# Kernel optimization log

Measured on AMD Instinct MI355X. Metric: run time of the kernel, lower is better.

Reference implementation:

```python
import jax, jax.numpy as jnp
from jax import lax
import numpy as np

D_MODEL = 1024
BATCH = 4
SEQ = 4096
DEPTH = 2

PLE_DIM = 256
R_HEADS = 4
R_DK = 64
R_DV = 128
R_CHUNK = 128
ROPE_BASE = 10000.0
M_HEADS = 4
M_DK = 64
M_DV = 128
M_CHUNK = 64
M_CONV = 4
AB_MIX = R_HEADS * R_DV + M_HEADS * M_DV
AB_SIZES = (R_HEADS * R_DK, R_HEADS * R_DK, R_HEADS * R_DV, R_HEADS * R_DV,
            M_HEADS * M_DK, M_HEADS * M_DK, M_HEADS * M_DV, M_HEADS * M_DV,
            M_HEADS, M_HEADS)
AB_COLS = sum(AB_SIZES)
N_HEADS = 16
N_KV_GROUPS = 2
HEAD_DIM = 64
CMP_BLOCK = 32
CMP_STRIDE = 16
CMP_HIDDEN = 256
SLC_BLOCK = 64
N_SELECT = 16
WINDOW = 512
Q_BLOCK = 128
NSA_SIZES = (N_HEADS * HEAD_DIM,) + (N_KV_GROUPS * HEAD_DIM,) * 6 + (N_HEADS * 3,)
NSA_COLS = sum(NSA_SIZES)
D_FF = 2816
FFN_CONV = 3

NEG = -1e30
BIG = 1e30
EPS = 1e-6


def rms_norm(x, g):
    xf = x.astype(jnp.float32)
    y = xf * lax.rsqrt(jnp.mean(xf * xf, axis=-1, keepdims=True) + EPS)
    return (y * g.astype(jnp.float32)).astype(x.dtype)


def split_cols(z, sizes):
    return jnp.split(z, np.cumsum(sizes)[:-1].tolist(), axis=-1)


def causal_dwconv(x, w, b):
    K = w.shape[0]
    T = x.shape[1]
    xp = jnp.pad(x, ((0, 0), (K - 1, 0), (0, 0)))
    y = b
    for j in range(K):
        y = y + xp[:, j:j + T] * w[j]
    return y


def to_chunks(x, L):
    B, T = x.shape[:2]
    x = x.reshape((B, T // L, L) + x.shape[2:])
    return jnp.moveaxis(x, (1, 2), (0, 3))


def from_chunks(y):
    y = jnp.moveaxis(y, (0, 3), (1, 2))
    return y.reshape((y.shape[0], y.shape[1] * y.shape[2]) + y.shape[3:])


def rotary(x, pos):
    half = x.shape[-1] // 2
    inv = ROPE_BASE ** (-jnp.arange(half, dtype=jnp.float32) / half)
    ang = pos[:, None] * inv[None, :]
    cos = jnp.cos(ang)[:, None, :]
    sin = jnp.sin(ang)[:, None, :]
    x1, x2 = x[..., :half], x[..., half:]
    return jnp.concatenate([x1 * cos - x2 * sin, x1 * sin + x2 * cos], axis=-1)


def retention_chunkwise(q, k, v):
    B, T, H, DK = q.shape
    DV = v.shape[-1]
    L = R_CHUNK
    log_g = jnp.log1p(-jnp.exp2(-5.0 - jnp.arange(H, dtype=jnp.float32)))
    idx = jnp.arange(L, dtype=jnp.float32)
    diff = idx[:, None] - idx[None, :]
    causal = diff >= 0
    dmask = jnp.where(causal, jnp.exp(jnp.where(causal, diff, 0.0)[None] * log_g[:, None, None]), 0.0)
    q_dec = jnp.exp((idx + 1.0)[None, :] * log_g[:, None])
    k_dec = jnp.exp((L - 1.0 - idx)[None, :] * log_g[:, None])
    c_dec = jnp.exp(L * log_g)

    def step(R, xs):
        qc, kc, vc = xs
        s = jnp.einsum('bhld,bhmd->bhlm', qc, kc) * dmask
        o = (jnp.einsum('bhlm,bhme->bhle', s, vc)
             + jnp.einsum('bhld,bhde->bhle', qc, R) * q_dec[..., None])
        R = c_dec[:, None, None] * R + jnp.einsum('bhmd,bhme->bhde', kc * k_dec[..., None], vc)
        return R, o

    R0 = jnp.zeros((B, H, DK, DV), jnp.float32)
    _, o = lax.scan(step, R0, (to_chunks(q, L), to_chunks(k, L), to_chunks(v, L)))
    return from_chunks(o)


def mlstm_chunkwise(q, k, v, ig, lf):
    B, T, H, DK = q.shape
    DV = v.shape[-1]
    L = M_CHUNK
    causal = jnp.tril(jnp.ones((L, L), dtype=bool))

    def step(carry, xs):
        C, n, m = carry
        qc, kc, vc, ic, fc = xs
        b = jnp.cumsum(fc, axis=-1)
        dlog = jnp.where(causal, b[..., :, None] - b[..., None, :] + ic[..., None, :], NEG)
        inter = b + m[..., None]
        m_t = jnp.maximum(inter, jnp.max(dlog, axis=-1))
        s = jnp.einsum('bhld,bhsd->bhls', qc, kc) * jnp.exp(dlog - m_t[..., None])
        w_inter = jnp.exp(inter - m_t)
        num = (jnp.einsum('bhls,bhse->bhle', s, vc)
               + w_inter[..., None] * jnp.einsum('bhld,bhde->bhle', qc, C))
        den = jnp.sum(s, axis=-1) + w_inter * jnp.einsum('bhld,bhd->bhl', qc, n)
        h = num / jnp.maximum(jnp.abs(den), jnp.exp(-m_t))[..., None]
        b_last = b[..., -1]
        wlog = b_last[..., None] - b + ic
        m_new = jnp.maximum(b_last + m, jnp.max(wlog, axis=-1))
        decay = jnp.exp(b_last + m - m_new)
        wk = kc * jnp.exp(wlog - m_new[..., None])[..., None]
        C = decay[..., None, None] * C + jnp.einsum('bhsd,bhse->bhde', wk, vc)
        n = decay[..., None] * n + jnp.sum(wk, axis=2)
        return (C, n, m_new), h

    init = (jnp.zeros((B, H, DK, DV), jnp.float32), jnp.zeros((B, H, DK), jnp.float32),
            jnp.zeros((B, H), jnp.float32))
    xs = (to_chunks(q, L), to_chunks(k, L), to_chunks(v, L), to_chunks(ig, L), to_chunks(lf, L))
    _, h = lax.scan(step, init, xs)
    return from_chunks(h)


def ab_mixer(h, w_in, conv_w, conv_b, ret_g, ig_b, fg_b, m_g, w_out):
    B, T, _ = h.shape
    z = (h @ w_in).astype(jnp.float32)
    rq, rk, rv, rg, mq, mk, mv, mo, mi, mf = split_cols(z, AB_SIZES)
    pos = jnp.arange(T, dtype=jnp.float32)
    rq = rotary(rq.reshape(B, T, R_HEADS, R_DK), pos)
    rk = rotary(rk.reshape(B, T, R_HEADS, R_DK), pos) * (R_DK ** -0.5)
    ret = retention_chunkwise(rq, rk, rv.reshape(B, T, R_HEADS, R_DV))
    ret = rms_norm(ret, ret_g.reshape(R_HEADS, R_DV)).reshape(B, T, -1) * jax.nn.silu(rg)
    mqk = jax.nn.silu(causal_dwconv(jnp.concatenate([mq, mk], axis=-1), conv_w, conv_b))
    mq, mk = jnp.split(mqk, 2, axis=-1)
    hm = mlstm_chunkwise(mq.reshape(B, T, M_HEADS, M_DK) * (M_DK ** -0.5),
                         mk.reshape(B, T, M_HEADS, M_DK),
                         mv.reshape(B, T, M_HEADS, M_DV),
                         mi + ig_b,
                         jax.nn.log_sigmoid(mf + fg_b))
    mlstm = jax.nn.sigmoid(mo) * rms_norm(hm, m_g.reshape(M_HEADS, M_DV)).reshape(B, T, -1)
    y = jnp.concatenate([ret, mlstm], axis=-1) @ w_out
    return y.astype(h.dtype)


def nsa_mixer(h, w_in, q_g, k_g, pos_k, pos_v, w1k, w2k, w1v, w2v, gate_b, w_out):
    B, T, _ = h.shape
    G, HG, HD = N_KV_GROUPS, N_HEADS // N_KV_GROUPS, HEAD_DIM
    z = (h @ w_in).astype(jnp.float32)
    q, kc, vc, ks, vs, kw, vw, gt = split_cols(z, NSA_SIZES)
    q = rms_norm(q.reshape(B, T, G, HG, HD), q_g).transpose(0, 2, 3, 1, 4)

    def kv(t):
        return t.reshape(B, T, G, HD)

    nc = (T - CMP_BLOCK) // CMP_STRIDE + 1
    c_start = jnp.arange(nc) * CMP_STRIDE
    cidx = c_start[:, None] + jnp.arange(CMP_BLOCK)[None, :]

    def compress(t, pos, w1, w2):
        blk = kv(t)[:, cidx] + pos[:, None, :]
        blk = blk.transpose(0, 3, 1, 2, 4).reshape(B, G, nc, CMP_BLOCK * HD)
        return jax.nn.gelu(blk @ w1) @ w2

    kc = rms_norm(compress(kc, pos_k, w1k, w2k), k_g[0])
    vc = compress(vc, pos_v, w1v, w2v)
    ks = rms_norm(kv(ks), k_g[1]).transpose(0, 2, 1, 3)
    vs = kv(vs).transpose(0, 2, 1, 3)
    kw = rms_norm(kv(kw), k_g[2]).transpose(0, 2, 1, 3)
    vw = kv(vw).transpose(0, 2, 1, 3)
    ns = T // SLC_BLOCK
    n_sel = min(N_SELECT, ns)
    ks_blk = ks.reshape(B, G, ns, SLC_BLOCK, HD)
    vs_blk = vs.reshape(B, G, ns, SLC_BLOCK, HD)
    pad = ((0, 0), (0, 0), (WINDOW, 0), (0, 0))
    kw_pad = jnp.pad(kw, pad)
    vw_pad = jnp.pad(vw, pad)
    gates = jax.nn.sigmoid(gt.reshape(B, T, G, HG, 3) + gate_b.reshape(G, HG, 3)).transpose(0, 2, 3, 1, 4)
    cmp_end = c_start + CMP_BLOCK - 1
    sj = jnp.arange(ns)
    overlap = ((c_start[:, None] < (sj[None, :] + 1) * SLC_BLOCK)
               & (c_start[:, None] + CMP_BLOCK > sj[None, :] * SLC_BLOCK)).astype(jnp.float32)
    scale = HD ** -0.5
    bi = jnp.arange(B)[:, None, None, None]
    gi = jnp.arange(G)[None, :, None, None]

    def query_block(qb):
        t0 = qb * Q_BLOCK
        tpos = t0 + jnp.arange(Q_BLOCK)
        qq = lax.dynamic_slice_in_dim(q, t0, Q_BLOCK, axis=3)
        s = jnp.einsum('bghqd,bgnd->bghqn', qq, kc) * scale
        cvalid = cmp_end[None, :] <= tpos[:, None]
        p_c = jnp.where(cvalid, jax.nn.softmax(jnp.where(cvalid, s, NEG), axis=-1), 0.0)
        o_cmp = jnp.einsum('bghqn,bgnd->bghqd', p_c, vc)
        imp = jnp.einsum('bghqn,ns->bgqs', p_c, overlap)
        cur = tpos // SLC_BLOCK
        forced = (sj[None, :] == 0) | (sj[None, :] == cur[:, None]) | (sj[None, :] == cur[:, None] - 1)
        bvalid = sj[None, :] <= cur[:, None]
        score = jnp.where(forced, BIG, jnp.where(bvalid, imp, NEG))
        _, sel = lax.top_k(score, n_sel)
        kg = ks_blk[bi, gi, sel]
        vg = vs_blk[bi, gi, sel]
        kpos = sel[..., None] * SLC_BLOCK + jnp.arange(SLC_BLOCK)
        smask = (kpos <= tpos[:, None, None])[:, :, None]
        s = jnp.einsum('bghqd,bgqnkd->bghqnk', qq, kg) * scale
        s = jnp.where(smask, s, NEG).reshape(B, G, HG, Q_BLOCK, n_sel * SLC_BLOCK)
        p_s = jax.nn.softmax(s, axis=-1).reshape(B, G, HG, Q_BLOCK, n_sel, SLC_BLOCK)
        o_slc = jnp.einsum('bghqnk,bgqnkd->bghqd', p_s, vg)
        kwb = lax.dynamic_slice_in_dim(kw_pad, t0, WINDOW + Q_BLOCK, axis=2)
        vwb = lax.dynamic_slice_in_dim(vw_pad, t0, WINDOW + Q_BLOCK, axis=2)
        wpos = t0 - WINDOW + jnp.arange(WINDOW + Q_BLOCK)
        wmask = ((wpos[None, :] <= tpos[:, None]) & (wpos[None, :] > tpos[:, None] - WINDOW)
                 & (wpos[None, :] >= 0))
        s = jnp.einsum('bghqd,bgkd->bghqk', qq, kwb) * scale
        p_w = jax.nn.softmax(jnp.where(wmask, s, NEG), axis=-1)
        o_win = jnp.einsum('bghqk,bgkd->bghqd', p_w, vwb)
        g = lax.dynamic_slice_in_dim(gates, t0, Q_BLOCK, axis=3)
        return g[..., 0:1] * o_cmp + g[..., 1:2] * o_slc + g[..., 2:3] * o_win

    o = lax.map(query_block, jnp.arange(T // Q_BLOCK))
    o = o.transpose(1, 0, 4, 2, 3, 5).reshape(B, T, N_HEADS * HD)
    return (o @ w_out).astype(h.dtype)


def conv_ffn(h, w_up, conv_w, conv_b, w_down):
    a, b = jnp.split(h @ w_up, 2, axis=-1)
    a = causal_dwconv(a, conv_w, conv_b)
    return (jax.nn.gelu(a) * b) @ w_down

# ... rest of the reference not shown
```

## Files before the change

kernel.hip:

```cpp
#include <hip/hip_runtime.h>
#include <hip/hip_cooperative_groups.h>
#include <cstdio>
#include <type_traits>
namespace cg = cooperative_groups;

#define DI __device__ __forceinline__
typedef unsigned short u16;
typedef unsigned long long u64;
typedef __attribute__((ext_vector_type(8))) short bf16x8;
typedef __attribute__((ext_vector_type(16))) float f32x16;
typedef __attribute__((ext_vector_type(4))) unsigned u32x4;
typedef __attribute__((ext_vector_type(2))) unsigned u32x2;
#define MFMA(a, b, c) __builtin_amdgcn_mfma_f32_32x32x16_bf16((a), (b), (c), 0, 0, 0)

#ifndef USE_CG
#define USE_CG 0
#endif
#if USE_CG
#define GSYNC() grid.sync()
#else
#define GSYNC() ctr_barrier((unsigned*)(P.ws + O_BAR) + 4096 - 64, bar_gen)
#endif
#ifndef RESTRICT
#define RESTRICT 0
// ... 802 lines not shown
            const size_t rbase = (size_t)(m0 + wm * 64 + 4 * hh) * 1024 + n0 + wn * 64 + r;
            float rv[2][2][16];
#pragma unroll
            for (int mi = 0; mi < 2; ++mi)
#pragma unroll
                for (int ni = 0; ni < 2; ++ni)
#pragma unroll
                    for (int i = 0; i < 16; ++i) rv[mi][ni][i] = resid[rbase + (size_t)(mi * 32 + (i & 3) + 8 * (i >> 2)) * 1024 + ni * 32];
            float sqv[2][16];
#pragma unroll
            for (int mi = 0; mi < 2; ++mi)
#pragma unroll
                for (int i = 0; i < 16; ++i) {
                    float sq = 0.f;
#pragma unroll
                    for (int ni = 0; ni < 2; ++ni) {
                        const size_t o = rbase + (size_t)(mi * 32 + (i & 3) + 8 * (i >> 2)) * 1024 + ni * 32;
                        const float hv = rv[mi][ni][i] + scale * acc[mi][ni][i];
                        P.out[o] = hv;
                        if (hb_out) hb_out[o] = f2bf(hv);
                        sq += hv * hv;
                    }
                    sqv[mi][i] = sq;
                }
            if (ss_out) {
#pragma unroll
                for (int mi = 0; mi < 2; ++mi)
#pragma unroll
                    for (int i = 0; i < 16; ++i) {
                        const float s = red32(sqv[mi][i]);
                        if (r == 0) atomicAdd(ss_out + (m0 + wm * 64 + mi * 32 + crow(i, hh)), ss_fix(s));
                    }
            }
        }
    };
    auto ffn_up_phase = [&](int li, const u16* hb, const u64* ss_in, u64* sse, bool do_ss) __attribute__((always_inline)) {
        const u16* Wt = (const u16*)(ws + O_WUP + li * SZ_WUP);
        const u16* Wp = (const u16*)(ws + O_WPLE + li * SZ_WPLE);
        u16* ACT = (u16*)(ws + O_ACT);
        u16* ERAW = (u16*)(ws + O_ERAW);
        const float* cw = P.ffn_conv_w + li * 3 * 2816;
        const float* cb = P.ffn_conv_b + li * 2816;
        const float* pin = P.p + (size_t)li * MT * 256;
        u16* SA = (u16*)smem;
        u16* SB = SA + 128 * 66;
        for (int pass = 0; pass < 2; ++pass)
        for (int tile = blk; tile < (pass ? tile_bound(128, 8) : tile_bound(132, 44)); tile += nblk) {
            f32x16 acc[2][2];
            int mt, nt; if (!tile_decode(tile, pass ? 128 : 132, pass ? 8 : 44, mt, nt)) continue;
            if (pass == 0) {
                const int b = mt / 33, jt = mt % 33, tok0 = jt * 126 - 2, n0 = nt * 128;
                const u16* Ab = hb + (size_t)b * 4096 * DM;
                gemm_main<false>(acc, [&](int row) { int tk = tok0 + row; tk = tk < 0 ? 0 : (tk > 4095 ? 4095 : tk); return Ab + (size_t)tk * DM; }, 1, Wt, 1024, n0, 1024, As, Bs);
                __syncthreads();
#pragma unroll
                for (int mi = 0; mi < 2; ++mi)
#pragma unroll
                    for (int i = 0; i < 16; ++i) {
                        const int rl = wm * 64 + mi * 32 + crow(i, hh);
                        const int tok = tok0 + rl;
                        const int tkc = tok < 0 ? 0 : (tok > 4095 ? 4095 : tok);
                        const float rs = ss_rstd(ss_in[b * 4096 + tkc]);
#pragma unroll
                        for (int ni = 0; ni < 2; ++ni) {
                            float v = acc[mi][ni][i] * rs;
                            if (tok < 0) v = 0.f;
                            (wn == 0 ? SA : SB)[rl * 66 + ni * 32 + r] = f2bf(v);
                        }
                    }
                __syncthreads();
                for (int e = tid; e < 126 * 64; e += 256) {
                    const int rl = 2 + (e >> 6), cl = e & 63, tok = tok0 + rl;
                    if (tok < 4096) {
                        const int f = nt * 64 + cl;
                        const float a = cb[f] + cw[f] * bf2f(SA[(rl - 2) * 66 + cl]) + cw[2816 + f] * bf2f(SA[(rl - 1) * 66 + cl]) + cw[5632 + f] * bf2f(SA[rl * 66 + cl]);
                        ACT[((size_t)b * 4096 + tok) * 2816 + f] = f2bf(gelu_tanh(a) * bf2f(SB[rl * 66 + cl]));
                    }
                }
            } else {
                const int m0 = mt * 128, n0 = nt * 128;
                const float* Ab = pin + (size_t)m0 * 256;
                gemm_main<true>(acc, [&](int row) { return Ab + (size_t)row * 256; }, 1, Wp, 256, n0, 256, As, Bs);
#pragma unroll
                for (int mi = 0; mi < 2; ++mi)
#pragma unroll
                    for (int i = 0; i < 16; ++i) {
                        const size_t row = m0 + wm * 64 + mi * 32 + crow(i, hh);
                        float sq = 0.f;
#pragma unroll
                        for (int ni = 0; ni < 2; ++ni) {
                            const int col = n0 + wn * 64 + ni * 32 + r;
                            const float v = acc[mi][ni][i];
                            ERAW[row * 1024 + col] = f2bf(v);
                            sq += v * v;
                        }
                        sq = red32(sq); if (do_ss && r == 0) atomicAdd(sse + row, ss_fix(sq));
                    }
            }
        }
    };
    auto gate_phase = [&](int li, const u16* hb, const u64* ss_in, const u64* sse, u16* hb_out, u64* ss_out, float scale) __attribute__((always_inline)) {
        const u16* Wt = (const u16*)(ws + O_WGATE + li * SZ_WGATE);
        const u16* ERAW = (const u16*)(ws + O_ERAW);
        const float* eg = P.ple_norm_g + li * 1024;
        for (int tile = blk; tile < tile_bound(128, 8); tile += nblk) {
            int mt, nt; if (!tile_decode(tile, 128, 8, mt, nt)) continue;
            const int m0 = mt * 128, n0 = nt * 128;
            f32x16 acc[2][2];
            const u16* Ab = hb + (size_t)m0 * DM;
            gemm_main<false>(acc, [&](int row) { return Ab + (size_t)row * DM; }, 1, Wt, 1024, n0, 1024, As, Bs);
            const size_t rbase = (size_t)(m0 + wm * 64 + 4 * hh) * 1024 + n0 + wn * 64 + r;
            float ov[2][2][16], ev[2][2][16], rsv[2][16], rev[2][16];
#pragma unroll
            for (int mi = 0; mi < 2; ++mi)
#pragma unroll
                for (int i = 0; i < 16; ++i) {
                    const int row = m0 + wm * 64 + mi * 32 + crow(i, hh);
                    rsv[mi][i] = ss_rstd(ss_in[row]);
                    rev[mi][i] = ss_rstd(sse[row]);
#pragma unroll
                    for (int ni = 0; ni < 2; ++ni) {
                        const size_t o = rbase + (size_t)(mi * 32 + (i & 3) + 8 * (i >> 2)) * 1024 + ni * 32;
                        ov[mi][ni][i] = P.out[o];
                        ev[mi][ni][i] = bf2f(ERAW[o]);
                    }
                }
            const float eg0 = eg[n0 + wn * 64 + r], eg1 = eg[n0 + wn * 64 + 32 + r];
            float sqv[2][16];
#pragma unroll
            for (int mi = 0; mi < 2; ++mi)
#pragma unroll
                for (int i = 0; i < 16; ++i) {
                    float sq = 0.f;
#pragma unroll
                    for (int ni = 0; ni < 2; ++ni) {
                        const size_t o = rbase + (size_t)(mi * 32 + (i & 3) + 8 * (i >> 2)) * 1024 + ni * 32;
                        const float gt = sigmoidf_(acc[mi][ni][i] * rsv[mi][i]);
                        const float e = ev[mi][ni][i] * rev[mi][i] * (ni ? eg1 : eg0);
                        const float hv = ov[mi][ni][i] + scale * gt * e;
                        P.out[o] = hv;
                        if (hb_out) hb_out[o] = f2bf(hv);
                        sq += hv * hv;
                    }
                    sqv[mi][i] = sq;
                }
            if (ss_out) {
#pragma unroll
                for (int mi = 0; mi < 2; ++mi)
#pragma unroll
                    for (int i = 0; i < 16; ++i) {
                        const float s = red32(sqv[mi][i]);
                        if (r == 0) atomicAdd(ss_out + (m0 + wm * 64 + mi * 32 + crow(i, hh)), ss_fix(s));
                    }
            }
        }
    };

    auto ph_6 = [&](bool dry) __attribute__((always_inline)) { if (!dry) resid_gemm(HB0, 1024, (const u16*)(ws + O_WABOUT), 1024, P.x, HB1, SS + 1 * MT, 1.f); else resid_gemm(HB0, 1024, (const u16*)(ws + O_WABOUT), 1024, P.out, (u16*)nullptr, (u64*)nullptr, 0.f); };
    auto ph_7 = [&](bool dry) __attribute__((always_inline)) { ffn_up_phase(0, HB1, SS + 1 * MT, SS + 6 * MT, !dry); };
    auto ph_8 = [&](bool dry) __attribute__((always_inline)) { if (!dry) resid_gemm((const u16*)(ws + O_ACT), 2816, (const u16*)(ws + O_WDOWN), 2816, P.out, HB0, SS + 2 * MT, 1.f); else resid_gemm((const u16*)(ws + O_ACT), 2816, (const u16*)(ws + O_WDOWN), 2816, P.out, (u16*)nullptr, (u64*)nullptr, 0.f); };
    auto ph_9 = [&](bool dry) __attribute__((always_inline)) { if (!dry) gate_phase(0, HB0, SS + 2 * MT, SS + 6 * MT, HB1, SS + 3 * MT, 1.f); else gate_phase(0, HB0, SS + 2 * MT, SS + 6 * MT, (u16*)nullptr, (u64*)nullptr, 0.f); };

    auto ph_10 = [&]() __attribute__((always_inline)) {
        const u16* Wt = (const u16*)(ws + O_WNSAIN);
        u16* QN = (u16*)(ws + O_QN); u16* KCVC = (u16*)(ws + O_KCVC); u16* KSN = (u16*)(ws + O_KSN); u16* KWN = (u16*)(ws + O_KWN);
        u16* VST = (u16*)(ws + O_VST); u16* VWT = (u16*)(ws + O_VWT); float* GT1 = (float*)(ws + O_GT1);
        const u64* ssin = SS + 3 * MT;
        for (int tile = blk; tile < tile_bound(128, 15); tile += nblk) {
            int mt, nt; if (!tile_decode(tile, 128, 15, mt, nt)) continue;
            const int m0 = mt * 128, n0 = nt * 128;
            f32x16 acc[2][2];
            const u16* Ab = HB1 + (size_t)m0 * DM;
            gemm_main<false>(acc, [&](int row) { return Ab + (size_t)row * DM; }, 1, Wt, 1024, n0, 1024, As, Bs);
            const int colw = n0 + wn * 64;
            float rsv[2][16];
#pragma unroll
            for (int mi = 0; mi < 2; ++mi)
#pragma unroll
                for (int i = 0; i < 16; ++i) rsv[mi][i] = ss_rstd(ssin[m0 + wm * 64 + mi * 32 + crow(i, hh)]);
#pragma unroll
            for (int mi = 0; mi < 2; ++mi) {
#pragma unroll
                for (int i4 = 0; i4 < 4; ++i4) {
                    float v0[4], v1[4];
                    const int rowb = m0 + wm * 64 + mi * 32 + 8 * i4 + 4 * hh;
#pragma unroll
                    for (int j = 0; j < 4; ++j) {
                        const float rs = rsv[mi][i4 * 4 + j];
                        v0[j] = acc[mi][0][i4 * 4 + j] * rs;
                        v1[j] = acc[mi][1][i4 * 4 + j] * rs;
                    }
                    const int bb = rowb >> 12, t = rowb & 4095;
                    if (nt < 8 || nt == 10 || nt == 12) {
                        const float* gn = (nt < 8) ? P.nsa_q_norm_g : (nt == 10 ? P.nsa_k_norm_g + 64 : P.nsa_k_norm_g + 128);
                        const float g0 = gn[r], g1 = gn[32 + r];
                        const float sc = (nt < 8) ? 0.125f * 1.4426950408889634f : 1.f;
#pragma unroll
                        for (int j = 0; j < 4; ++j) {
                            const float ss = red32(v0[j] * v0[j] + v1[j] * v1[j]);
                            const float rn = rsqrtf(ss * (1.f / 64.f) + EPS) * sc;
                            const u16 y0 = f2bf(v0[j] * rn * g0), y1 = f2bf(v1[j] * rn * g1);
                            if (nt < 8) { QN[(size_t)(rowb + j) * 1024 + colw + r] = y0; QN[(size_t)(rowb + j) * 1024 + colw + 32 + r] = y1; }
                            else {
                                u16* dst = (nt == 10) ? KSN : KWN;
                                dst[(size_t)(rowb + j) * 128 + wn * 64 + r] = y0; dst[(size_t)(rowb + j) * 128 + wn * 64 + 32 + r] = y1;
                            }
                        }
                    } else if (nt == 8 || nt == 9) {
                        const int cc = (nt - 8) * 128 + wn * 64;
#pragma unroll
                        for (int j = 0; j < 4; ++j) {
                            KCVC[(size_t)(rowb + j) * 256 + cc + r] = f2bf(v0[j]);
                            KCVC[(size_t)(rowb + j) * 256 + cc + 32 + r] = f2bf(v1[j]);
                        }
                    } else if (nt == 11 || nt == 13) {
                        u16* dst = (nt == 11) ? VST : VWT;
                        u32x2 o0 = {pk2(v0[0], v0[1]), pk2(v0[2], v0[3])}, o1 = {pk2(v1[0], v1[1]), pk2(v1[2], v1[3])};
                        *(u32x2*)(dst + ((size_t)(bb * 128 + wn * 64 + r)) * 4096 + t) = o0;
                        *(u32x2*)(dst + ((size_t)(bb * 128 + wn * 64 + 32 + r)) * 4096 + t) = o1;
                    } else {
                        if (wn == 0) {
#pragma unroll
                            for (int j = 0; j < 4; ++j) {
                                GT1[(size_t)(rowb + j) * 48 + r] = sigmoidf_(v0[j] + P.nsa_gate_b[r]);
                                if (r < 16) GT1[(size_t)(rowb + j) * 48 + 32 + r] = sigmoidf_(v1[j] + P.nsa_gate_b[32 + r]);
                            }
                        }
                    }
                }
            }
        }
    };

    auto ph_11 = [&]() __attribute__((always_inline)) {
        const u16* KCVC = (const u16*)(ws + O_KCVC);
        u16* HID = (u16*)(ws + O_HID);
        const float* B1 = (const float*)(ws + O_BIAS1);
        for (int tile = RB(5, blk, nblk); tile < 64; tile += RS(5, nblk)) {
            const int kv = tile >> 5, mt = (tile >> 1) & 15, nt = tile & 1, m0 = mt * 128, n0 = nt * 128;
            const u16* Wt = (const u16*)(ws + (kv ? O_WC1V : O_WC1K));
            f32x16 acc[2][2];
            gemm_main<false>(acc, [&](int row) {
                int R = m0 + row; R = R > 2039 ? 2039 : R;
                const int bg = R / 255, n = R - bg * 255, b = bg >> 1, g = bg & 1;
                return KCVC + ((size_t)b * 4096 + 16 * n) * 256 + kv * 128 + g * 64;
            }, 4, Wt, 2048, n0, 2048, As, Bs);
#pragma unroll
            for (int mi = 0; mi < 2; ++mi)
#pragma unroll
                for (int i = 0; i < 16; ++i) {
                    const int R = m0 + wm * 64 + mi * 32 + crow(i, hh);
#pragma unroll
                    for (int ni = 0; ni < 2; ++ni) {
                        const int col = n0 + wn * 64 + ni * 32 + r;
                        if (R < 2040) HID[((size_t)kv * 2048 + R) * 256 + col] = f2bf(gelu_tanh(acc[mi][ni][i] + B1[kv * 256 + col]));
                    }
                }
        }
    };

    auto ph_12 = [&]() __attribute__((always_inline)) {
        const u16* HID = (const u16*)(ws + O_HID);
        u16* KCN = (u16*)(ws + O_KCN);
        u16* VCT = (u16*)(ws + O_VCT);
        for (int tile = RB(6, blk, nblk); tile < 32; tile += RS(6, nblk)) {
            const int kv = tile >> 4, mt = tile & 15, m0 = mt * 128;
            const u16* Wt = (const u16*)(ws + (kv ? O_WC2V : O_WC2K));
            const u16* Ab = HID + ((size_t)kv * 2048 + m0) * 256;
            f32x16 acc[2][2];
            gemm_main<false>(acc, [&](int row) { return Ab + (size_t)row * 256; }, 1, Wt, 256, 0, 256, As, Bs);
            if (wn == 0) {
#pragma unroll
                for (int mi = 0; mi < 2; ++mi)
#pragma unroll
                    for (int i = 0; i < 16; ++i) {
                        const int R = m0 + wm * 64 + mi * 32 + crow(i, hh);
                        const float v0 = acc[mi][0][i], v1 = acc[mi][1][i];
                        const float ss = red32(v0 * v0 + v1 * v1);
                        if (R < 2040) {
                            const int bg = R / 255, n = R - bg * 255;
                            if (kv == 0) {
                                const float rn = rsqrtf(ss * (1.f / 64.f) + EPS);
                                KCN[((size_t)bg * 256 + n) * 64 + r] = f2bf(v0 * rn * P.nsa_k_norm_g[r]);
                                KCN[((size_t)bg * 256 + n) * 64 + 32 + r] = f2bf(v1 * rn * P.nsa_k_norm_g[32 + r]);
                            } else {
                                VCT[((size_t)bg * 64 + r) * 256 + n] = f2bf(v0);
                                VCT[((size_t)bg * 64 + 32 + r) * 256 + n] = f2bf(v1);
                            }
                        }
                    }
            }
        }
        for (int u = gtid; u < 8 * 64; u += gsz) { KCN[((size_t)(u >> 6) * 256 + 255) * 64 + (u & 63)] = 0; VCT[((size_t)u) * 256 + 255] = 0; }
    };

    auto ph_13 = [&]() __attribute__((always_inline)) {
        const u16* QN = (const u16*)(ws + O_QN);
        const u16* KCN = (const u16*)(ws + O_KCN);
        const u16* VCT = (const u16*)(ws + O_VCT);
        const float* GT1 = (const float*)(ws + O_GT1);
        u16* OCMP = (u16*)(ws + O_OCMP);
        u64* SEL = (u64*)(ws + O_SEL);
        float* sc_lds = (float*)smem + wave * (32 * 65);
        for (int u0 = blk * 4; u0 < 1024; u0 += nblk * 4) {
            const int u = u0 + wave;
            const int qt = u & 127, bg = u >> 7, b = bg >> 1, g = bg & 1, tq = qt * 32, t = tq + r;
            const size_t row = (size_t)b * 4096 + t;
            const int nkt = (tq >> 9) + 1;
            u16* kl = (u16*)smem;
            u16* vl = kl + 256 * 72;
            __syncthreads();
#pragma unroll
            for (int c8 = 0; c8 < 8; ++c8) {
                const int c = tid + 256 * c8;
                *(u32x4*)(kl + (c >> 3) * 72 + (c & 7) * 8) = *(const u32x4*)(KCN + ((size_t)bg * 256 + (c >> 3)) * 64 + (c & 7) * 8);
                *(u32x4*)(vl + (c >> 5) * 264 + (c & 31) * 8) = *(const u32x4*)(VCT + ((size_t)bg * 64 + (c >> 5)) * 256 + (c & 31) * 8);
            }
            __syncthreads();
            f32x16 imp[2];
            imp[0] = zero16(); imp[1] = zero16();
            for (int hg = 0; hg < 8; ++hg) {
                const int head = g * 8 + hg;
                bf16x8 bq[4];
#pragma unroll
                for (int st = 0; st < 4; ++st) bq[st] = ld16(QN + row * 1024 + head * 64 + 16 * st + 8 * hh);
                float m = -1e30f, l = 0.f;
                for (int kt = 0; kt < nkt; ++kt) {
                    f32x16 s = zero16();
#pragma unroll
                    for (int st = 0; st < 4; ++st) s = MFMA(ld16(kl + (kt * 32 + r) * 72 + 16 * st + 8 * hh), bq[st], s);
                    float mx = -1e30f;
#pragma unroll
                    for (int i = 0; i < 16; ++i) {
                        const int n = kt * 32 + crow(i, hh);
                        if (16 * n + 31 > t) s[i] = -1e30f;
                        mx = fmaxf(mx, s[i]);
                    }
                    mx = fmaxf(mx, __shfl_xor(mx, 32));
                    const float mn = fmaxf(m, mx);
                    float ps = 0.f;
#pragma unroll
                    for (int i = 0; i < 16; ++i) ps += __builtin_amdgcn_exp2f(s[i] - mn);
                    l = l * __builtin_amdgcn_exp2f(m - mn) + ps;
                    m = mn;
                }
                l += __shfl_xor(l, 32);
                const float inv = (t >= 31) ? 1.f / l : 0.f;
                f32x16 ao[2];
                ao[0] = zero16(); ao[1] = zero16();
                for (int kt = 0; kt < nkt; ++kt) {
                    f32x16 s = zero16();
#pragma unroll
                    for (int st = 0; st < 4; ++st) s = MFMA(ld16(kl + (kt * 32 + r) * 72 + 16 * st + 8 * hh), bq[st], s);
#pragma unroll
                    for (int i = 0; i < 16; ++i) {
                        const int n = kt * 32 + crow(i, hh);
                        s[i] = (16 * n + 31 > t) ? 0.f : __builtin_amdgcn_exp2f(s[i] - m) * inv;
                    }
#pragma unroll
                    for (int s2 = 0; s2 < 2; ++s2) {
                        const bf16x8 pb = packp(s, s2);
#pragma unroll
                        for (int dt = 0; dt < 2; ++dt) {
                            const u16* vp = vl + (dt * 32 + r) * 264 + kt * 32 + 16 * s2 + 4 * hh;
                            ao[dt] = MFMA(ld8x2(vp, vp + 8), pb, ao[dt]);
                        }
#pragma unroll
                        for (int bt = 0; bt < 2; ++bt) {
                            const int sb = bt * 32 + r;
                            bf16x8 ov;
#pragma unroll
                            for (int j = 0; j < 8; ++j) {
                                const int n = kt * 32 + 16 * s2 + 8 * (j >> 2) + 4 * hh + (j & 3);
                                ov[j] = (n >= 4 * sb - 1 && n <= 4 * sb + 3) ? (short)0x3F80 : (short)0;
                            }
                            imp[bt] = MFMA(ov, pb, imp[bt]);
                        }
                    }
                }
                const float g0 = GT1[row * 48 + head * 3 + 0];
#pragma unroll
                for (int dt = 0; dt < 2; ++dt)
#pragma unroll
                    for (int i4 = 0; i4 < 4; ++i4) {
                        const int d = dt * 32 + 8 * i4 + 4 * hh;
                        u32x2 ov = {pk2(ao[dt][i4 * 4 + 0] * g0, ao[dt][i4 * 4 + 1] * g0), pk2(ao[dt][i4 * 4 + 2] * g0, ao[dt][i4 * 4 + 3] * g0)};
                        *(u32x2*)(OCMP + row * 1024 + head * 64 + d) = ov;
                    }
            }
            const int cur = t >> 6;
            __syncthreads();
#pragma unroll
            for (int bt = 0; bt < 2; ++bt)
#pragma unroll
                for (int i = 0; i < 16; ++i) {
                    const int sb = bt * 32 + crow(i, hh);
                    const bool forced = (sb == 0) || (sb == cur) || (sb == cur - 1);
                    const float sc = forced ? 1e30f : (sb <= cur ? imp[bt][i] : -1e30f);
                    sc_lds[r * 65 + sb] = sc;
                }
            __syncthreads();
            for (int q = 0; q < 32; ++q) {
                const float v = sc_lds[q * 65 + lane];
                int cnt = 0;
                for (int sp = 0; sp < 64; ++sp) {
                    const float c = __shfl(v, sp);
                    cnt += ((c > v) || (c == v && sp < lane)) ? 1 : 0;
                }
                const u64 mask = __ballot(cnt < 16);
                if (lane == 0) SEL[(size_t)bg * 4096 + tq + q] = mask;
            }
        }
        __syncthreads();
    };

    auto ph_14 = [&]() __attribute__((always_inline)) {
        const u16* QN = (const u16*)(ws + O_QN);
        const u16* KSN = (const u16*)(ws + O_KSN); const u16* KWN = (const u16*)(ws + O_KWN);
        const u16* VST = (const u16*)(ws + O_VST); const u16* VWT = (const u16*)(ws + O_VWT);
        const float* GT1 = (const float*)(ws + O_GT1);
        const u16* OCMP = (const u16*)(ws + O_OCMP);
        const u64* SEL = (const u64*)(ws + O_SEL);
        u16* OBUF = (u16*)(ws + O_OBUF);
        constexpr int KST = 72, VSTR = 40, BUFEL = 32 * KST + 64 * VSTR;
        float mbound;
        {
            float gq = fabsf(P.nsa_q_norm_g[lane]);
            float gk = fmaxf(fabsf(P.nsa_k_norm_g[64 + lane]), fabsf(P.nsa_k_norm_g[128 + lane]));
#pragma unroll
            for (int off = 1; off < 64; off <<= 1) { gq = fmaxf(gq, __shfl_xor(gq, off)); gk = fmaxf(gk, __shfl_xor(gk, off)); }
            mbound = 8.f * 1.4426950408889634f * gq * gk * 1.02f;
        }
        u16* stage = (u16*)smem;
        int* tl = (int*)(stage + 2 * BUFEL);
        for (int item = blk; item < 1024; item += nblk) {
            const int kk = item / nblk, v = item - kk * nblk;
            const int q0 = v & 127, bg = (nblk == 256) ? ((v >> 7) * 4 + kk) : (item >> 7);
            const int qt = (nblk == 256) ? ((kk & 1) ? 127 - q0 : q0) : (item & 127);
            const int b = bg >> 1, g = bg & 1, tq = qt * 32, t = tq + r;
            const size_t rowb = (size_t)b * 4096, row = rowb + t;
            const int h0 = g * 8 + wave * 2;
            bf16x8 bq[2][4];
#pragma unroll
            for (int hd = 0; hd < 2; ++hd)
#pragma unroll
                for (int st = 0; st < 4; ++st) bq[hd][st] = ld16(QN + row * 1024 + (h0 + hd) * 64 + 16 * st + 8 * hh);
            const u64 selm = SEL[(size_t)bg * 4096 + t];
            unsigned ulo = (unsigned)selm, uhi = (unsigned)(selm >> 32);
#pragma unroll
            for (int off = 1; off < 32; off <<= 1) { ulo |= __shfl_xor(ulo, off); uhi |= __shfl_xor(uhi, off); }
            const u64 uni = ((u64)uhi << 32) | ulo;
            __syncthreads();
            if (tid == 0) {
                int n = 0;
                for (int kt = (qt > 16 ? qt - 16 : 0); kt <= qt; ++kt) tl[n++] = kt | (1 << 16);
                const int jmax = (tq + 31) >> 6;
                for (int j = 0; j <= jmax; ++j)
                    if ((uni >> j) & 1ull) { tl[n++] = 2 * j; if ((2 * j + 1) * 32 <= tq + 31) tl[n++] = 2 * j + 1; }
                tl[159] = n;
            }
            __syncthreads();
            const int ntile = tl[159];
            u32x4 kr[3], vr[3];
            auto ldt = [&](u32x4& kreg, u32x4& vreg, int e) __attribute__((always_inline)) {
                const int kt = e & 0xffff, br = e >> 16;
                const u16* Kp = br ? KWN : KSN;
                const u16* Vp = br ? VWT : VST;
                kreg = *(const u32x4*)(Kp + (rowb + kt * 32 + (tid >> 3)) * 128 + g * 64 + (tid & 7) * 8);
                vreg = *(const u32x4*)(Vp + ((size_t)(b * 128 + g * 64 + (tid >> 2))) * 4096 + kt * 32 + (tid & 3) * 8);
            };
            auto stt = [&](const u32x4& kreg, const u32x4& vreg, int p) __attribute__((always_inline)) {
                u16* kb = stage + p * BUFEL;
                *(u32x4*)(kb + (tid >> 3) * KST + (tid & 7) * 8) = kreg;
                *(u32x4*)(kb + 32 * KST + (tid >> 2) * VSTR + (tid & 3) * 8) = vreg;
            };
            f32x16 res[2][2], ao[2][2];
#pragma unroll
            for (int hd = 0; hd < 2; ++hd)
#pragma unroll
                for (int dt = 0; dt < 2; ++dt) { res[hd][dt] = zero16(); ao[hd][dt] = zero16(); }
            float l[2] = {0.f, 0.f};
            int curbr = 1;
            auto finalize = [&](int br) __attribute__((always_inline)) {
#pragma unroll
                for (int hd = 0; hd < 2; ++hd) {
                    const float lt = l[hd] + __shfl_xor(l[hd], 32);
                    const float gsc = GT1[row * 48 + (h0 + hd) * 3 + 1 + br] / lt;
#pragma unroll
                    for (int dt = 0; dt < 2; ++dt)
#pragma unroll
                        for (int i = 0; i < 16; ++i) { res[hd][dt][i] += ao[hd][dt][i] * gsc; ao[hd][dt][i] = 0.f; }
                    l[hd] = 0.f;
                }
            };
            ldt(kr[0], vr[0], tl[0]);
            if (1 < ntile) ldt(kr[1], vr[1], tl[1]);
            if (2 < ntile) ldt(kr[2], vr[2], tl[2]);
            stt(kr[0], vr[0], 0);
            if (3 < ntile) ldt(kr[0], vr[0], tl[3]);
            __syncthreads();
            for (int it0 = 0; it0 < ntile; it0 += 6) {
#pragma unroll
            for (int uu = 0; uu < 6; ++uu) {
                const int it = it0 + uu;
                if (it < ntile) {
                const int e = tl[it], kt = e & 0xffff, br = e >> 16, p = uu & 1;
                if (br != curbr) { finalize(curbr); curbr = br; }
                const u16* kb = stage + p * BUFEL;
                const u16* vb = kb + 32 * KST;
                f32x16 s[2];
                s[0] = zero16(); s[1] = zero16();
#pragma unroll
                for (int st = 0; st < 4; ++st) {
                    const bf16x8 a = *(const bf16x8*)(kb + r * KST + 16 * st + 8 * hh);
                    s[0] = MFMA(a, bq[0][st], s[0]);
                    s[1] = MFMA(a, bq[1][st], s[1]);
                }
                const bool bsel = br ? true : (((selm >> (kt >> 1)) & 1ull) != 0);
                const bool interior = (kt * 32 + 31 <= tq) && (!br || kt * 32 >= tq - 480);
                const bool needmask = !interior || (__ballot(!bsel) != 0ull);
                if (needmask) {
#pragma unroll
                    for (int i = 0; i < 16; ++i) {
                        const int pk = kt * 32 + crow(i, hh);
                        bool ok = bsel && (pk <= t);
                        if (br) ok = ok && (pk > t - 512);
                        if (!ok) { s[0][i] = -1e30f; s[1][i] = -1e30f; }
                    }
                }
#pragma unroll
                for (int hd = 0; hd < 2; ++hd) {
                    float ps = 0.f;
#pragma unroll
                    for (int i = 0; i < 16; ++i) { s[hd][i] = __builtin_amdgcn_exp2f(s[hd][i] - mbound); ps += s[hd][i]; }
                    l[hd] += ps;
                }
#pragma unroll
                for (int s2 = 0; s2 < 2; ++s2) {
                    const bf16x8 pb0 = packp(s[0], s2), pb1 = packp(s[1], s2);
#pragma unroll
                    for (int dt = 0; dt < 2; ++dt) {
                        const u16* vp = vb + (dt * 32 + r) * VSTR + 16 * s2 + 4 * hh;
                        const bf16x8 av = ld8x2(vp, vp + 8);
                        ao[0][dt] = MFMA(av, pb0, ao[0][dt]);
                        ao[1][dt] = MFMA(av, pb1, ao[1][dt]);
                    }
                }
                if (it + 1 < ntile) {
                    stt(kr[(uu + 1) % 3], vr[(uu + 1) % 3], p ^ 1);
                    if (it + 4 < ntile) ldt(kr[(uu + 1) % 3], vr[(uu + 1) % 3], tl[it + 4]);
                }
                __syncthreads();
                }
            }
            }
            finalize(curbr);
#pragma unroll
            for (int hd = 0; hd < 2; ++hd)
#pragma unroll
                for (int dt = 0; dt < 2; ++dt)
#pragma unroll
                    for (int i4 = 0; i4 < 4; ++i4) {
                        const int d = dt * 32 + 8 * i4 + 4 * hh;
                        const u32x2 oc = *(const u32x2*)(OCMP + row * 1024 + (h0 + hd) * 64 + d);
                        u32x2 ov = {pk2(res[hd][dt][i4 * 4 + 0] + bflo(oc.x), res[hd][dt][i4 * 4 + 1] + bfhi(oc.x)),
                                    pk2(res[hd][dt][i4 * 4 + 2] + bflo(oc.y), res[hd][dt][i4 * 4 + 3] + bfhi(oc.y))};
                        *(u32x2*)(OBUF + row * 1024 + (h0 + hd) * 64 + d) = ov;
                    }
        }
        __syncthreads();
    };

    auto ph_15 = [&](bool dry) __attribute__((always_inline)) { if (!dry) resid_gemm((const u16*)(ws + O_OBUF), 1024, (const u16*)(ws + O_WNSAOUT), 1024, P.out, HB0, SS + 4 * MT, 1.f); else resid_gemm((const u16*)(ws + O_OBUF), 1024, (const u16*)(ws + O_WNSAOUT), 1024, P.out, (u16*)nullptr, (u64*)nullptr, 0.f); };
    auto ph_16 = [&](bool dry) __attribute__((always_inline)) { ffn_up_phase(1, HB0, SS + 4 * MT, SS + 7 * MT, !dry); };
    auto ph_17 = [&](bool dry) __attribute__((always_inline)) { if (!dry) resid_gemm((const u16*)(ws + O_ACT), 2816, (const u16*)(ws + O_WDOWN + SZ_WDOWN), 2816, P.out, HB1, SS + 5 * MT, 1.f); else resid_gemm((const u16*)(ws + O_ACT), 2816, (const u16*)(ws + O_WDOWN + SZ_WDOWN), 2816, P.out, (u16*)nullptr, (u64*)nullptr, 0.f); };
    auto ph_18 = [&](bool dry) __attribute__((always_inline)) { gate_phase(1, HB1, SS + 5 * MT, SS + 7 * MT, (u16*)nullptr, (u64*)nullptr, dry ? 0.f : 1.f); };
#define RUNA(k) do { if (PH(k)) ph_##k(); GSYNC(); if ((DUPMASK >> (k)) & 1) { ph_##k(); GSYNC(); } } while (0)
#define RUNB(k) do { if (PH(k)) ph_##k(false); GSYNC(); if ((DUPMASK >> (k)) & 1) { ph_##k(true); GSYNC(); } } while (0)
    RUNA(0); RUNA(1); RUNA(2); RUNA(3); RUNA(4); RUNA(5);
    RUNB(6); RUNB(7); RUNB(8); RUNB(9);
    RUNA(10); RUNA(11); RUNA(12); RUNA(13); RUNA(14);
    RUNB(15); RUNB(16); RUNB(17);
    if (PH(18)) ph_18(false);
    if ((DUPMASK >> 18) & 1) { GSYNC(); ph_18(true); }
}

extern "C" void kernel_launch(void* const* d_in, const int* in_sizes, int n_in, void* d_out, int out_size, void* d_ws, size_t ws_size, hipStream_t stream) {
    static int grid_blocks = 0;
    if (grid_blocks == 0) {
        if (n_in != 32 || out_size != MT * DM || ws_size < WS_NEED) {
            fprintf(stderr, "kernel_launch: unexpected problem (n_in %d, out %d, ws %zu)\n", n_in, out_size, ws_size);
            grid_blocks = -1;
            return;
        }
        int dev = 0, cus = 0, per_cu = 0;
        (void)hipGetDevice(&dev);
        (void)hipDeviceGetAttribute(&cus, hipDeviceAttributeMultiprocessorCount, dev);
        (void)hipOccupancyMaxActiveBlocksPerMultiprocessor(&per_cu, fwd_megakernel, 256, 0);
        if (per_cu < 1) per_cu = 1;
        if (per_cu > 1) per_cu = 1;
        grid_blocks = cus * per_cu;
    }
    if (grid_blocks < 0) return;
    Params p{};
    const float** pp = (const float**)&p;
    for (int i = 0; i < 32; ++i) pp[i] = (const float*)d_in[i];
    p.out = (float*)d_out;
    p.ws = (char*)d_ws;
    (void)hipMemsetAsync((char*)d_ws + O_BAR, 0, 16384, stream);
    void* args[] = {&p};
    hipError_t e = hipLaunchCooperativeKernel((void*)fwd_megakernel, dim3(grid_blocks), dim3(256), args, 0, stream);
    if (e != hipSuccess) fprintf(stderr, "cooperative launch failed: %s (grid %d)\n", hipGetErrorString(e), grid_blocks);
}
```

Before: 3.777 ms.

## Use static score bound to fuse compressed-attention softmax into a single pass

Replaces the two-pass online softmax in the compressed-branch attention with a single pass. Each exponent is offset by a fixed upper bound on the scores, derived from the maximum absolute QK-norm gains (unit-norm q/k times 8 times log2e). Normalisation by the row sum is deferred to the end, applied to the output gate and the importance accumulators. This removes the second QK MFMA pass and the per-tile max/rescale work. The risk is underflow when actual scores sit far below the bound, and the approach depends on the normalised-q/k bound being correct.

```diff
diff --git a/kernel.hip b/kernel.hip
--- a/kernel.hip
+++ b/kernel.hip
@@ -1128,6 +1128,13 @@
         u16* OCMP = (u16*)(ws + O_OCMP);
         u64* SEL = (u64*)(ws + O_SEL);
         float* sc_lds = (float*)smem + wave * (32 * 65);
+        float mbound4;
+        {
+            float gq = fabsf(P.nsa_q_norm_g[lane]), gk = fabsf(P.nsa_k_norm_g[lane]);
+#pragma unroll
+            for (int off = 1; off < 64; off <<= 1) { gq = fmaxf(gq, __shfl_xor(gq, off)); gk = fmaxf(gk, __shfl_xor(gk, off)); }
+            mbound4 = 8.f * 1.4426950408889634f * gq * gk * 1.02f;
+        }
         for (int u0 = blk * 4; u0 < 1024; u0 += nblk * 4) {
             const int u = u0 + wave;
             const int qt = u & 127, bg = u >> 7, b = bg >> 1, g = bg & 1, tq = qt * 32, t = tq + r;
@@ -1150,38 +1157,18 @@
                 bf16x8 bq[4];
 #pragma unroll
                 for (int st = 0; st < 4; ++st) bq[st] = ld16(QN + row * 1024 + head * 64 + 16 * st + 8 * hh);
-                float m = -1e30f, l = 0.f;
+                f32x16 ao[2], ih[2];
+                ao[0] = zero16(); ao[1] = zero16(); ih[0] = zero16(); ih[1] = zero16();
+                float l = 0.f;
                 for (int kt = 0; kt < nkt; ++kt) {
                     f32x16 s = zero16();
 #pragma unroll
                     for (int st = 0; st < 4; ++st) s = MFMA(ld16(kl + (kt * 32 + r) * 72 + 16 * st + 8 * hh), bq[st], s);
-                    float mx = -1e30f;
 #pragma unroll
                     for (int i = 0; i < 16; ++i) {
                         const int n = kt * 32 + crow(i, hh);
-                        if (16 * n + 31 > t) s[i] = -1e30f;
-                        mx = fmaxf(mx, s[i]);
-                    }
-                    mx = fmaxf(mx, __shfl_xor(mx, 32));
-                    const float mn = fmaxf(m, mx);
-                    float ps = 0.f;
-#pragma unroll
-                    for (int i = 0; i < 16; ++i) ps += __builtin_amdgcn_exp2f(s[i] - mn);
-                    l = l * __builtin_amdgcn_exp2f(m - mn) + ps;
-                    m = mn;
-                }
-                l += __shfl_xor(l, 32);
-                const float inv = (t >= 31) ? 1.f / l : 0.f;
-                f32x16 ao[2];
-                ao[0] = zero16(); ao[1] = zero16();
-                for (int kt = 0; kt < nkt; ++kt) {
-                    f32x16 s = zero16();
-#pragma unroll
-                    for (int st = 0; st < 4; ++st) s = MFMA(ld16(kl + (kt * 32 + r) * 72 + 16 * st + 8 * hh), bq[st], s);
-#pragma unroll
-                    for (int i = 0; i < 16; ++i) {
-                        const int n = kt * 32 + crow(i, hh);
-                        s[i] = (16 * n + 31 > t) ? 0.f : __builtin_amdgcn_exp2f(s[i] - m) * inv;
+                        s[i] = (16 * n + 31 > t) ? 0.f : __builtin_amdgcn_exp2f(s[i] - mbound4);
+                        l += s[i];
                     }
 #pragma unroll
                     for (int s2 = 0; s2 < 2; ++s2) {
@@ -1200,11 +1187,17 @@
                                 const int n = kt * 32 + 16 * s2 + 8 * (j >> 2) + 4 * hh + (j & 3);
                                 ov[j] = (n >= 4 * sb - 1 && n <= 4 * sb + 3) ? (short)0x3F80 : (short)0;
                             }
-                            imp[bt] = MFMA(ov, pb, imp[bt]);
+                            ih[bt] = MFMA(ov, pb, ih[bt]);
                         }
                     }
                 }
-                const float g0 = GT1[row * 48 + head * 3 + 0];
+                l += __shfl_xor(l, 32);
+                const float inv = (t >= 31) ? 1.f / l : 0.f;
+#pragma unroll
+                for (int bt = 0; bt < 2; ++bt)
+#pragma unroll
+                    for (int i = 0; i < 16; ++i) imp[bt][i] += ih[bt][i] * inv;
+                const float g0 = GT1[row * 48 + head * 3 + 0] * inv;
 #pragma unroll
                 for (int dt = 0; dt < 2; ++dt)
 #pragma unroll
```

Result: no change. 3.725 ms (-1.4%).
